# Kernel optimization log

Measured on AMD Instinct MI355X. Metric: run time of the kernel, lower is better.

## Reference

```python
import jax, jax.numpy as jnp
from jax import lax
import numpy as np

D_MODEL = 1024
BATCH = 8
SEQ = 2048
DEPTH = 1
DEC_BATCH = 16
DEC_SEQ = 16
PAST_LEN = 2048

CHUNK = 64
QBLOCK = 128
EPS = 1e-6
NEG_INF = -1e30

GDN_HEADS = 8
GDN_DK = 64
GDN_DV = 64
CONV_W = 4
GDN_QK_DIM = GDN_HEADS * GDN_DK
GDN_V_DIM = GDN_HEADS * GDN_DV
GDN_CONV_DIM = 2 * GDN_QK_DIM + GDN_V_DIM

MLA_HEADS = 8
QK_NOPE = 64
QK_ROPE = 32
QK_HEAD = QK_NOPE + QK_ROPE
V_HEAD = 64
Q_LORA = 384
KV_LORA = 256
ROPE_THETA = 10000.0
MLA_V_DIM = MLA_HEADS * V_HEAD

D_FF = 4 * D_MODEL
ADA_DIM = 6 * D_MODEL

IN_SIZES = (GDN_QK_DIM, GDN_QK_DIM, GDN_V_DIM, GDN_V_DIM, GDN_HEADS, GDN_HEADS,
            Q_LORA, KV_LORA, QK_ROPE, D_MODEL, D_MODEL)
IN_DIM = sum(IN_SIZES)


def rmsnorm(x, g):
    xf = x.astype(jnp.float32)
    y = xf * lax.rsqrt(jnp.mean(xf * xf, axis=-1, keepdims=True) + EPS)
    return (y * g.astype(jnp.float32)).astype(x.dtype)


def l2norm(x):
    xf = x.astype(jnp.float32)
    return xf * lax.rsqrt(jnp.sum(xf * xf, axis=-1, keepdims=True) + EPS)


def split_cols(t, sizes):
    return jnp.split(t, np.cumsum(sizes)[:-1].tolist(), axis=-1)


def rope_tables(pos):
    inv = ROPE_THETA ** (-jnp.arange(0, QK_ROPE, 2, dtype=jnp.float32) / QK_ROPE)
    ang = pos.astype(jnp.float32)[:, None] * inv[None, :]
    return jnp.cos(ang), jnp.sin(ang)


def rope(x, cos, sin):
    x1, x2 = jnp.split(x.astype(jnp.float32), 2, axis=-1)
    return jnp.concatenate([x1 * cos - x2 * sin, x2 * cos + x1 * sin], axis=-1).astype(x.dtype)


def causal_conv_silu(x, buf, w):
    L = x.shape[1]
    xp = jnp.concatenate([buf.astype(x.dtype), x], axis=1)
    y = sum(xp[:, i:i + L, :] * w[i] for i in range(CONV_W))
    return jax.nn.silu(y), xp[:, -(CONV_W - 1):, :]


def to_blocks(t, n, chunk):
    B, L, H = t.shape[:3]
    t = t.reshape((B, n, chunk, H) + t.shape[3:])
    return jnp.moveaxis(t, (1, 3), (0, 2))


def gated_delta_rule(q, k, v, g, beta, state0, chunk):
    B, L, H, DK = q.shape
    DV = v.shape[-1]
    n = L // chunk
    qc, kc, vc = to_blocks(q, n, chunk), to_blocks(k, n, chunk), to_blocks(v, n, chunk)
    gc = jnp.cumsum(to_blocks(g, n, chunk), axis=-1)
    bc = to_blocks(beta, n, chunk)
    idx = jnp.arange(chunk)
    causal = idx[:, None] >= idx[None, :]
    strict = idx[:, None] > idx[None, :]
    gdiff = gc[..., :, None] - gc[..., None, :]
    decay = jnp.where(causal, jnp.exp(jnp.where(causal, gdiff, 0.0)), 0.0)
    kk = jnp.einsum('nbhid,nbhjd->nbhij', kc, kc)
    a_mat = jnp.where(strict, bc[..., :, None] * kk * decay, 0.0) + jnp.eye(chunk, dtype=kk.dtype)
    u = lax.linalg.triangular_solve(a_mat, vc * bc[..., None], left_side=True, lower=True,
                                    unit_diagonal=True)
    w = lax.linalg.triangular_solve(a_mat, kc * (bc * jnp.exp(gc))[..., None], left_side=True,
                                    lower=True, unit_diagonal=True)
    qk = jnp.einsum('nbhid,nbhjd->nbhij', qc, kc) * decay

    def step(s, inp):
        q_i, k_i, u_i, w_i, g_i, qk_i = inp
        v_new = u_i - jnp.einsum('bhck,bhkv->bhcv', w_i, s)
        o_i = (jnp.einsum('bhck,bhkv->bhcv', q_i * jnp.exp(g_i)[..., None], s)
               + jnp.einsum('bhij,bhjv->bhiv', qk_i, v_new))
        g_last = g_i[..., -1:]
        s = (s * jnp.exp(g_last)[..., None]
             + jnp.einsum('bhck,bhcv->bhkv', k_i * jnp.exp(g_last - g_i)[..., None], v_new))
        return s, o_i

    s_final, o = lax.scan(step, state0, (qc, kc, u, w, gc, qk))
    o = jnp.moveaxis(o, (0, 2), (1, 3)).reshape(B, L, H, DV)
    return o, s_final


def gdn_branch(q, k, v, z, a, b, state0, conv0, lw):
    B, L, _ = q.shape
    dt = q.dtype
    qkv, conv_new = causal_conv_silu(jnp.concatenate([q, k, v], axis=-1), conv0, lw['gdn_conv_w'])
    q, k, v = jnp.split(qkv, [GDN_QK_DIM, 2 * GDN_QK_DIM], axis=-1)
    q = l2norm(q.reshape(B, L, GDN_HEADS, GDN_DK)) * (GDN_DK ** -0.5)
    k = l2norm(k.reshape(B, L, GDN_HEADS, GDN_DK))
    v = v.reshape(B, L, GDN_HEADS, GDN_DV).astype(jnp.float32)
    beta = jax.nn.sigmoid(b.astype(jnp.float32))
    g = -jnp.exp(lw['gdn_a_log'].astype(jnp.float32)) * jax.nn.softplus(
        a.astype(jnp.float32) + lw['gdn_dt_bias'].astype(jnp.float32))
    o, state = gated_delta_rule(q, k, v, g, beta, state0.astype(jnp.float32), min(CHUNK, L))
    o = rmsnorm(o, lw['gdn_norm_g']) * jax.nn.silu(z.reshape(B, L, GDN_HEADS, GDN_DV).astype(jnp.float32))
    y = o.reshape(B, L, GDN_V_DIM).astype(dt) @ lw['w_gdn_out']
    return y, state.astype(state0.dtype), conv_new


def mla_queries_and_latents(c_q, c_kv, k_r, pos, lw):
    B, L, _ = c_q.shape
    cos, sin = rope_tables(pos)
    q = (rmsnorm(c_q, lw['mla_q_norm_g']) @ lw['w_uq']).reshape(B, L, MLA_HEADS, QK_HEAD)
    q = jnp.concatenate([q[..., :QK_NOPE], rope(q[..., QK_NOPE:], cos[:, None, :], sin[:, None, :])], axis=-1)
    q = rmsnorm(q, lw['q_head_norm_g'])
    ckv = rmsnorm(c_kv, lw['mla_kv_norm_g'])
    krope = rope(k_r, cos, sin)
    return q, ckv, krope


def mla_expand_kv(ckv, krope, lw):
    B, L, _ = ckv.shape
    kv = (ckv @ lw['w_ukv']).reshape(B, L, MLA_HEADS, QK_NOPE + V_HEAD)
    k_nope, v = kv[..., :QK_NOPE], kv[..., QK_NOPE:]
    k_pe = jnp.broadcast_to(krope[:, :, None, :], (B, L, MLA_HEADS, QK_ROPE))
    k = rmsnorm(jnp.concatenate([k_nope, k_pe.astype(k_nope.dtype)], axis=-1), lw['k_head_norm_g'])
    return k, v


def chunk_causal_attention(q, k, v):
    B, S, H, Dq = q.shape
    nb = S // QBLOCK
    qb = jnp.moveaxis(q.reshape(B, nb, QBLOCK, H, Dq), 1, 0)
    starts = jnp.arange(nb) * QBLOCK
    key_chunk = jnp.arange(S) // CHUNK

    def one_block(args):
        q_blk, start = args
        q_chunk = (start + jnp.arange(QBLOCK)) // CHUNK
        s = jnp.einsum('bqhd,bkhd->bhqk', q_blk, k).astype(jnp.float32) * (QK_HEAD ** -0.5)
        s = jnp.where(key_chunk[None, :] <= q_chunk[:, None], s, NEG_INF)
        p = jax.nn.softmax(s, axis=-1).astype(v.dtype)
        return jnp.einsum('bhqk,bkhd->bqhd', p, v)

    o = lax.map(one_block, (qb, starts))
    return jnp.moveaxis(o, 0, 1).reshape(B, S, H * v.shape[-1])


def full_attention(q, k, v):
    B, Lq, H, _ = q.shape
    s = jnp.einsum('bqhd,bkhd->bhqk', q, k).astype(jnp.float32) * (QK_HEAD ** -0.5)
    p = jax.nn.softmax(s, axis=-1).astype(v.dtype)
    return jnp.einsum('bhqk,bkhd->bqhd', p, v).reshape(B, Lq, H * v.shape[-1])


def trunk_layer(x, c, pos, gdn_state0, gdn_conv0, ckv_past, krope_past, lw):
    mod = (jax.nn.silu(c) @ lw['ada_w'] + lw['ada_b'])[:, None, :]
    shift1, scale1, gate1, shift2, scale2, gate2 = jnp.split(mod, 6, axis=-1)
    h = rmsnorm(x, lw['norm1_g']) * (1.0 + scale1) + shift1
    (q_a, k_a, v_a, z_a, a_a, b_a, c_q, c_kv, k_r, gl_a, gl_b) = split_cols(h @ lw['w_in'], IN_SIZES)
    y_a, gdn_state, gdn_conv = gdn_branch(q_a, k_a, v_a, z_a, a_a, b_a, gdn_state0, gdn_conv0, lw)
    q, ckv_new, krope_new = mla_queries_and_latents(c_q, c_kv, k_r, pos, lw)
    if ckv_past is None:
        k, v = mla_expand_kv(ckv_new, krope_new, lw)
        o_b = chunk_causal_attention(q, k, v)
    else:
        ckv_all = jnp.concatenate([ckv_past.astype(ckv_new.dtype), ckv_new], axis=1)
        krope_all = jnp.concatenate([krope_past.astype(krope_new.dtype), krope_new], axis=1)
        k, v = mla_expand_kv(ckv_all, krope_all, lw)
        o_b = full_attention(q, k, v)
    y_b = o_b @ lw['w_mla_out']
    merged = jax.nn.sigmoid(gl_a) * y_a + jax.nn.sigmoid(gl_b) * y_b
    x = x + gate1 * (merged @ lw['w_o'])
    h2 = rmsnorm(x, lw['norm2_g']) * (1.0 + scale2) + shift2
    x = x + gate2 * (jnp.square(jax.nn.relu(h2 @ lw['w_ff1'])) @ lw['w_ff2'])
    return x, ckv_new, krope_new, gdn_state, gdn_conv


def setup_inputs(seed: int = 0) -> dict:
    key = jax.random.key(seed)
    ks = jax.random.split(key, 28)
    f32 = jnp.float32

    def nrm(k, shape, scale=1.0):
        return jax.random.normal(k, shape, f32) * scale

    def gain(k, shape):
        return 1.0 + 0.02 * jax.random.normal(k, shape, f32)

    dt = jnp.exp(jax.random.uniform(ks[14], (DEPTH, GDN_HEADS), f32, np.log(1e-3), np.log(1e-1)))
    return {
        'x_prompt': nrm(ks[0], (BATCH, SEQ, D_MODEL)),
        'x_sample': nrm(ks[1], (DEC_BATCH, DEC_SEQ, D_MODEL)),
        'c_prompt': nrm(ks[2], (BATCH, D_MODEL)),
        'c_sample': nrm(ks[3], (DEC_BATCH, D_MODEL)),
        'cache_mla_ckv': nrm(ks[4], (DEPTH, DEC_BATCH, PAST_LEN, KV_LORA)),
        'cache_mla_krope': nrm(ks[5], (DEPTH, DEC_BATCH, PAST_LEN, QK_ROPE)),
        'state_gdn': nrm(ks[6], (DEPTH, DEC_BATCH, GDN_HEADS, GDN_DK, GDN_DV), 0.1),
        'state_gdn_conv': nrm(ks[7], (DEPTH, DEC_BATCH, CONV_W - 1, GDN_CONV_DIM)),
        'ada_w': nrm(ks[8], (DEPTH, D_MODEL, ADA_DIM), 0.5 * D_MODEL ** -0.5),
        'ada_b': nrm(ks[9], (DEPTH, ADA_DIM), 0.01),
        'norm1_g': gain(ks[10], (DEPTH, D_MODEL)),
        'w_in': nrm(ks[11], (DEPTH, D_MODEL, IN_DIM), D_MODEL ** -0.5),
        'gdn_conv_w': nrm(ks[12], (DEPTH, CONV_W, GDN_CONV_DIM), CONV_W ** -0.5),
        'gdn_a_log': jnp.log(jax.random.uniform(ks[13], (DEPTH, GDN_HEADS), f32, 1.0, 16.0)),
        'gdn_dt_bias': dt + jnp.log(-jnp.expm1(-dt)),
        'gdn_norm_g': gain(ks[15], (DEPTH, GDN_DV)),
        'w_gdn_out': nrm(ks[16], (DEPTH, GDN_V_DIM, D_MODEL), GDN_V_DIM ** -0.5),
        'mla_q_norm_g': gain(ks[17], (DEPTH, Q_LORA)),
        'w_uq': nrm(ks[18], (DEPTH, Q_LORA, MLA_HEADS * QK_HEAD), Q_LORA ** -0.5),
        'mla_kv_norm_g': gain(ks[19], (DEPTH, KV_LORA)),
        'w_ukv': nrm(ks[20], (DEPTH, KV_LORA, MLA_HEADS * (QK_NOPE + V_HEAD)), KV_LORA ** -0.5),
        'q_head_norm_g': gain(ks[21], (DEPTH, QK_HEAD)),
        'k_head_norm_g': gain(ks[22], (DEPTH, QK_HEAD)),
        'w_mla_out': nrm(ks[23], (DEPTH, MLA_V_DIM, D_MODEL), MLA_V_DIM ** -0.5),
        'w_o': nrm(ks[24], (DEPTH, D_MODEL, D_MODEL), D_MODEL ** -0.5),
        'norm2_g': gain(ks[25], (DEPTH, D_MODEL)),
        'w_ff1': nrm(ks[26], (DEPTH, D_MODEL, D_FF), D_MODEL ** -0.5),
# ... rest of the reference not shown
```

## Files before the change

kernel.hip:

```cpp
#include <hip/hip_runtime.h>
#include <hip/hip_cooperative_groups.h>
#include <cstdio>
#include <cstdint>
namespace cg = cooperative_groups;

#ifndef REP_GEMM
#define REP_GEMM 0x111111111111ull
#endif
#define REPK(k) ((int)((REP_GEMM >> (4 * (k))) & 15))
#ifndef MK_XSYNC
#define MK_XSYNC 0
#endif
#ifndef MK_PHMASK
#define MK_PHMASK 0xFFF
#endif
#ifndef MK_SPLIT
#define MK_SPLIT 0
#endif

#define LAS __attribute__((address_space(3)))
typedef unsigned short bf16_t;
typedef short bf16x8 __attribute__((ext_vector_type(8)));
typedef float f32x4 __attribute__((ext_vector_type(4)));
typedef float f32x2 __attribute__((ext_vector_type(2)));
typedef float f32x16 __attribute__((ext_vector_type(16)));
typedef unsigned u32x4 __attribute__((ext_vector_type(4)));
typedef unsigned u32x2 __attribute__((ext_vector_type(2)));

constexpr int DM = 1024, BP = 8, SP = 2048, BS = 16, SS = 16, PAST = 2048;
constexpr int MP = BP * SP, MS = BS * SS, MR = MP + MS;
constexpr int SKV = PAST + SS;
constexpr int KR = MP + BS * SKV;
constexpr int NIN = 4784, NINP = 4864;
constexpr int DFF = 4096;
constexpr float EPS = 1e-6f;

constexpr size_t O_Y = 0, O_CKVP = 17039360, O_KRP = 21233664, O_STP = 21757952, O_CVP = 22020096,
// ... 14 lines not shown
constexpr size_t WS_WF2 = WS_WF1 + (size_t)4096 * 1024 * 2;
constexpr size_t WS_WEND = WS_WF2 + (size_t)4096 * 1024 * 2;
static_assert(WS_WEND <= 32 * MiB, "weights region");
constexpr size_t WS_H = 32 * MiB;
constexpr size_t WS_CKVROWS = 32 * MiB;
constexpr size_t WS_OMLA = 32 * MiB;
constexpr size_t WS_GQKV = 64 * MiB + 512 * KiB;
constexpr size_t WS_VT = WS_GQKV;
constexpr size_t WS_Z = 113 * MiB + 256 * KiB;
constexpr size_t WS_CQ = 129 * MiB + 512 * KiB;
constexpr size_t WS_CKVRAW = WS_CQ + (size_t)MR * 384 * 2;
constexpr size_t WS_KRRAW = WS_CKVRAW + (size_t)MR * 256 * 2;
constexpr size_t WS_AB = WS_KRRAW + (size_t)MR * 32 * 4;
static_assert(WS_AB + (size_t)MR * 16 * 4 <= 153 * MiB, "small proj outputs");
constexpr size_t WS_PREP = 153 * MiB;
constexpr size_t REC_BYTES = 41024;
static_assert(WS_PREP + (size_t)2048 * REC_BYTES <= 256 * MiB, "prep region");
constexpr size_t WS_KBUF = 153 * MiB;
constexpr size_t WS_QRAW = WS_KBUF + (size_t)KR * 768 * 2;
static_assert(WS_QRAW + (size_t)MR * 768 * 2 <= 256 * MiB, "qraw");
constexpr size_t WS_MERGED = 153 * MiB;
constexpr size_t WS_HID = 64 * MiB + 512 * KiB;
static_assert(WS_HID + (size_t)MR * DFF * 2 <= 256 * MiB, "hid");
constexpr size_t VT_SAMPLE_OFF = (size_t)BP * 8 * 64 * SP;

constexpr int LDS_BYTES = 147456 + 64;
constexpr int CW_BAR = 4096;
constexpr int NPHASE = 12;

__device__ __forceinline__ unsigned cvt_pk_bf16(float lo, float hi) { unsigned r; asm volatile("v_cvt_pk_bf16_f32 %0, %1, %2" : "=v"(r) : "v"(lo), "v"(hi)); return r; }
__device__ __forceinline__ float bflo(unsigned u) { return __uint_as_float(u << 16); }
__device__ __forceinline__ float bfhi(unsigned u) { return __uint_as_float(u & 0xffff0000u); }
__device__ __forceinline__ float bf2f(bf16_t b) { return __uint_as_float((unsigned)b << 16); }
__device__ __forceinline__ bf16_t f2bf(float f) { return (bf16_t)(cvt_pk_bf16(f, 0.f) & 0xffffu); }
__device__ __forceinline__ float wave_sum(float v) {
#pragma unroll
    for (int o = 1; o < 64; o <<= 1) v += __shfl_xor(v, o);
    return v;
}
__device__ __forceinline__ float wave_max(float v) {
#pragma unroll
    for (int o = 1; o < 64; o <<= 1) v = fmaxf(v, __shfl_xor(v, o));
    return v;
}
__device__ __forceinline__ float sigmoidf_(float x) { return 1.f / (1.f + __expf(-x)); }
__device__ __forceinline__ float siluf_(float x) { return x / (1.f + __expf(-x)); }
__device__ __forceinline__ u32x4 pack8(const float* v) { u32x4 w; w.x = cvt_pk_bf16(v[0], v[1]); w.y = cvt_pk_bf16(v[2], v[3]); w.z = cvt_pk_bf16(v[4], v[5]); w.w = cvt_pk_bf16(v[6], v[7]); return w; }
__device__ __forceinline__ int mod_row(int r) { return r < MP ? (r >> 11) : 8 + ((r - MP) >> 4); }

namespace pg8 {
constexpr int BM = 256, BK = 64, HALF = 128, HTB = HALF * BK * 2, STAGE_BYTES = 8 * HTB, NXCD = 8, WGM = 8;
__host__ __device__ __forceinline__ int lds_byte(int r, int c) { const int st = (r >> 4) * 2 + (c >> 5), rr = r & 15, cc = c & 31, ob = rr * 64 + cc * 2; return st * 1024 + (ob ^ (((ob >> 9) & 1) << 5)); }
__host__ __device__ __forceinline__ void stage_rc(int b, int& R, int& C) { const int st = b / 1024, sb = b % 1024, swz = sb ^ (((sb >> 9) & 1) << 5); R = (st >> 1) * 16 + swz / 64; C = (st & 1) * 32 + (swz % 64) / 2; }
__host__ __device__ __forceinline__ int perm32(int rho) { const int n = rho >> 4, i = rho & 15; return 8 * (i >> 2) + 4 * n + (i & 3); }

struct Unit { int pm, pn, sel; };
struct Gemm { const bf16_t* A[2]; const bf16_t* Bt[2]; int lda, ldb, K; };

struct StaticOrder {
    int nM, nN, nwg, G, c, rep;
    __device__ void init(int nM_, int nN_, int G_, int c_, int rep_ = 1) { nM = nM_; nN = nN_; nwg = nM * nN; G = G_; c = c_; rep = rep_; }
    __device__ bool next(int i, Unit& u) const {
        const long L = (long)(i / rep) * G + c; if (L >= nwg) return false;
        int wgid = (int)L; { const int q = nwg / NXCD, r = nwg % NXCD, xcd = wgid % NXCD, off = wgid / NXCD; wgid = (xcd < r ? xcd * (q + 1) : r * (q + 1) + (xcd - r) * q) + off; }
        const int nig = WGM * nN, gid = wgid / nig, fm = gid * WGM, gsz = (nM - fm) < WGM ? (nM - fm) : WGM;
        u.pm = fm + ((wgid % nig) % gsz); u.pn = (wgid % nig) / gsz; u.sel = 0; return true;
    }
};
struct DualOrder {
    StaticOrder S;
    __device__ bool next(int i, Unit& u) const { const bool ok = S.next(i >> 1, u); u.sel = i & 1; return ok; }
};

template <class Epi, class Sched>
__device__ __forceinline__ void gemm_phase(LAS unsigned char* lds, const Gemm g, const Sched& S, const Epi& E) {
    const int tid = threadIdx.x, wid = __builtin_amdgcn_readfirstlane(tid >> 6), lane = tid & 63, wr = wid >> 2, wc = wid & 3, fr = lane & 15, fq = lane >> 4;
    const int K = g.K, nt = K / BK;
    unsigned voffA[2], voffB[2];
#pragma unroll
    for (int i = 0; i < 2; ++i) { int R, C; stage_rc(tid * 16 + i * 8192, R, C); const int Rb = Epi::PERM ? ((R & ~31) + perm32(R & 31)) : R;
        voffA[i] = (unsigned)(R * g.lda + C) * 2u; voffB[i] = (unsigned)(Rb * g.ldb + C) * 2u; }
    const size_t kstep = (size_t)(BK * 2);
    const size_t hstepA = (size_t)HALF * g.lda * 2, hstepB = (size_t)HALF * g.ldb * 2;
    const size_t tstepA = 2 * hstepA, tstepB = 2 * hstepB;
    const unsigned ldsw = (unsigned)wid * 1024u;
    const int aoff = lds_byte(wr * 64 + fr, fq * 8), boff = lds_byte(wc * 32 + fr, fq * 8);
#define PG8_SA(b, h) (((b) * 2 + (h)) * HTB)
#define PG8_SB(b, h) ((4 + (b) * 2 + (h)) * HTB)
#define PG8_STAGE(bufoff, gbase, voff) do { _Pragma("unroll") for (int _i = 0; _i < 2; ++_i) \
        __builtin_amdgcn_global_load_lds((const unsigned*)((const char*)(gbase) + (voff)[_i]), (LAS unsigned*)(lds + (bufoff) + ldsw + _i * 8192), 16, 0, 0); } while (0)
#define PG8_LDA(dst, b, h) do { _Pragma("unroll") for (int m = 0; m < 4; ++m) _Pragma("unroll") for (int k = 0; k < 2; ++k) dst[m][k] = *(const LAS bf16x8*)(lds + PG8_SA(b, h) + aoff + m * 2048 + k * 1024); } while (0)
#define PG8_LDB(dst, b, h) do { _Pragma("unroll") for (int n = 0; n < 2; ++n) _Pragma("unroll") for (int k = 0; k < 2; ++k) dst[n][k] = *(const LAS bf16x8*)(lds + PG8_SB(b, h) + boff + n * 2048 + k * 1024); } while (0)
#define PG8_MMA(ai, bj, At, Bt) do { __builtin_amdgcn_s_setprio(1); _Pragma("unroll") for (int m = 0; m < 4; ++m) _Pragma("unroll") for (int n = 0; n < 2; ++n) _Pragma("unroll") for (int k = 0; k < 2; ++k) \
        acc[ai][bj][m][n] = __builtin_amdgcn_mfma_f32_16x16x32_bf16(Bt[n][k], At[m][k], acc[ai][bj][m][n], 0, 0, 0); __builtin_amdgcn_s_setprio(0); } while (0)
#define PG8_WAIT_V(n) asm volatile("s_waitcnt vmcnt(" #n ")" ::: "memory")
#define PG8_WAIT_L(n) asm volatile("s_waitcnt lgkmcnt(" #n ")" ::: "memory")
#define PG8_BAR __builtin_amdgcn_s_barrier()
#define PG8_SCHED __builtin_amdgcn_sched_barrier(0)
    Unit cur, nxt; int ui = 0;
    if (!S.next(0, cur)) return;
    f32x4 acc[2][2][4][2];
#pragma unroll
    for (int a = 0; a < 2; ++a)
#pragma unroll
        for (int b = 0; b < 2; ++b)
#pragma unroll
            for (int m = 0; m < 4; ++m)
#pragma unroll
                for (int n = 0; n < 2; ++n) acc[a][b][m][n] = (f32x4){0.f, 0.f, 0.f, 0.f};
    bf16x8 At[4][2], B0[2][2], B1[2][2];
    const char* cA = (const char*)(cur.sel ? g.A[1] : g.A[0]) + (size_t)cur.pm * tstepA; const char* cB = (const char*)(cur.sel ? g.Bt[1] : g.Bt[0]) + (size_t)cur.pn * tstepB;
    PG8_STAGE(PG8_SB(0, 0), cB, voffB); PG8_STAGE(PG8_SB(0, 1), cB + hstepB, voffB); PG8_STAGE(PG8_SA(0, 0), cA, voffA); PG8_STAGE(PG8_SA(0, 1), cA + hstepA, voffA);
    if (wr == 1) PG8_BAR;
    PG8_WAIT_V(2); PG8_BAR;
    PG8_STAGE(PG8_SB(1, 0), cB + kstep, voffB); PG8_STAGE(PG8_SA(1, 0), cA + kstep, voffA); PG8_STAGE(PG8_SB(1, 1), cB + hstepB + kstep, voffB);
    PG8_WAIT_V(6); PG8_BAR;
    for (;;) {
        const bool has_next = S.next(ui + 1, nxt);
        const char* nA = has_next ? (const char*)(nxt.sel ? g.A[1] : g.A[0]) + (size_t)nxt.pm * tstepA : cA; const char* nB = has_next ? (const char*)(nxt.sel ? g.Bt[1] : g.Bt[0]) + (size_t)nxt.pn * tstepB : cB;
#pragma unroll 1
        for (int t = 0; t < nt; t += 2) {
            const bool last = (t == nt - 2);
            const char* a1 = cA + (size_t)(t + 1) * kstep;
            const char* a2 = last ? nA : cA + (size_t)(t + 2) * kstep; const char* b2 = last ? nB : cB + (size_t)(t + 2) * kstep;
            const char* a3 = a2 + kstep; const char* b3 = b2 + kstep;
            PG8_LDB(B0, 0, 0); PG8_LDB(B1, 0, 1); PG8_SCHED; PG8_LDA(At, 0, 0); PG8_STAGE(PG8_SA(1, 1), a1 + hstepA, voffA);
            PG8_WAIT_V(8); PG8_WAIT_L(0); PG8_BAR; PG8_MMA(0, 0, At, B0); PG8_MMA(0, 1, At, B1); PG8_BAR; PG8_SCHED;
            PG8_LDA(At, 0, 1); PG8_STAGE(PG8_SB(0, 0), b2, voffB); PG8_STAGE(PG8_SB(0, 1), b2 + hstepB, voffB); PG8_STAGE(PG8_SA(0, 0), a2, voffA);
            PG8_WAIT_V(8); PG8_WAIT_L(0); PG8_BAR; PG8_MMA(1, 0, At, B0); PG8_MMA(1, 1, At, B1); PG8_BAR; PG8_SCHED;
            PG8_LDB(B0, 1, 0); PG8_LDB(B1, 1, 1); PG8_SCHED; PG8_LDA(At, 1, 0); PG8_STAGE(PG8_SA(0, 1), a2 + hstepA, voffA);
            PG8_WAIT_V(8); PG8_WAIT_L(0); PG8_BAR; PG8_MMA(0, 0, At, B0); PG8_MMA(0, 1, At, B1); PG8_BAR; PG8_SCHED;
            PG8_LDA(At, 1, 1); PG8_STAGE(PG8_SB(1, 0), b3, voffB); PG8_STAGE(PG8_SB(1, 1), b3 + hstepB, voffB); PG8_STAGE(PG8_SA(1, 0), a3, voffA);
            PG8_WAIT_V(8); PG8_WAIT_L(0); PG8_BAR; PG8_MMA(1, 0, At, B0); PG8_MMA(1, 1, At, B1); PG8_BAR; PG8_SCHED;
        }
        if (wr == 0) PG8_BAR;
        E(acc, cur, wr, wc, fr, fq);
        if (!has_next) break;
#pragma unroll
        for (int a = 0; a < 2; ++a)
#pragma unroll
            for (int b = 0; b < 2; ++b)
#pragma unroll
// ... 4 lines not shown
        if (wr == 1) PG8_BAR;
    }
    PG8_WAIT_V(0);
    PG8_BAR;
#undef PG8_SA
#undef PG8_SB
#undef PG8_STAGE
#undef PG8_LDA
#undef PG8_LDB
#undef PG8_MMA
#undef PG8_WAIT_V
#undef PG8_WAIT_L
#undef PG8_BAR
#undef PG8_SCHED
}
}
using pg8::Unit;

#define EPI_ARGS const f32x4 (&acc)[2][2][4][2], const Unit& u, int wr, int wc, int fr, int fq
__device__ __forceinline__ u32x4 pack_v(const f32x4 v0, const f32x4 v1) { u32x4 w; w.x = cvt_pk_bf16(v0[0], v0[1]); w.y = cvt_pk_bf16(v0[2], v0[3]); w.z = cvt_pk_bf16(v1[0], v1[1]); w.w = cvt_pk_bf16(v1[2], v1[3]); return w; }

struct EpiProj {
    static constexpr bool PERM = true;
    bf16_t *gqkv, *z, *gl, *ckvraw, *cq; float *krraw, *ab;
    __device__ __forceinline__ void operator()(EPI_ARGS) const {
        const int pn = u.pn; bf16_t* base; int pitch;
        if (pn < 6) { base = gqkv + pn * 256; pitch = 1536; } else if (pn < 8) { base = z + (pn - 6) * 256; pitch = 512; }
        else if (pn < 16) { base = gl + (pn - 8) * 256; pitch = 2048; } else if (pn == 16) { base = ckvraw; pitch = 256; }
        else if (pn == 17) { base = cq; pitch = 384; } else { base = cq + 256; pitch = 384; }
#pragma unroll
        for (int ai = 0; ai < 2; ++ai)
#pragma unroll
            for (int m = 0; m < 4; ++m) { const size_t row = (size_t)u.pm * 256 + ai * 128 + wr * 64 + m * 16 + fr;
#pragma unroll
                for (int bj = 0; bj < 2; ++bj) { const int ct = bj * 128 + wc * 32 + 8 * fq; const f32x4 v0 = acc[ai][bj][m][0], v1 = acc[ai][bj][m][1];
                    if (pn < 18 || bj == 0) { *(u32x4*)(base + row * pitch + ct) = pack_v(v0, v1); }
                    else if (wc == 0) { float* d = krraw + row * 32 + 8 * fq; *(f32x4*)d = v0; *(f32x4*)(d + 4) = v1; }
                    else if (wc == 1 && fq < 2) { float* d = ab + row * 16 + 8 * fq; *(f32x4*)d = v0; *(f32x4*)(d + 4) = v1; }
                } }
    }
};
template <int ACT> struct EpiBf16 {
    static constexpr bool PERM = true;
    bf16_t* O; int ldc;
    __device__ __forceinline__ void operator()(EPI_ARGS) const {
#pragma unroll
        for (int ai = 0; ai < 2; ++ai)
#pragma unroll
            for (int m = 0; m < 4; ++m) { const size_t row = (size_t)u.pm * 256 + ai * 128 + wr * 64 + m * 16 + fr;
#pragma unroll
                for (int bj = 0; bj < 2; ++bj) { const int col = u.pn * 256 + bj * 128 + wc * 32 + 8 * fq; f32x4 v0 = acc[ai][bj][m][0], v1 = acc[ai][bj][m][1];
// ... 32 lines not shown
                bf16_t* d = K + (size_t)R * 768 + head * 96 + 8 * fq;
                *(u32x4*)d = pack8(o0); *(u32x4*)(d + 32) = pack8(o1); *(u32x4*)(d + 64) = pack8(o2); }
    }
};
struct EpiVT {
    static constexpr bool PERM = true;
    bf16_t* VT;
    __device__ __forceinline__ void operator()(EPI_ARGS) const {
        size_t coff[2]; int pitch[2];
#pragma unroll
        for (int bj = 0; bj < 2; ++bj) { const int R0 = u.pn * 256 + bj * 128 + wc * 32 + 8 * fq;
            if (R0 < MP) { coff[bj] = (size_t)(R0 >> 11) * 8 * 64 * SP + (R0 & 2047); pitch[bj] = SP; }
            else { const int q = R0 - MP, s = q / SKV, j = q - s * SKV; coff[bj] = VT_SAMPLE_OFF + (size_t)s * 8 * 64 * SKV + j; pitch[bj] = SKV; } }
#pragma unroll
        for (int ai = 0; ai < 2; ++ai)
#pragma unroll
            for (int m = 0; m < 4; ++m) { const int f = u.pm * 256 + ai * 128 + wr * 64 + m * 16 + fr;
#pragma unroll
                for (int bj = 0; bj < 2; ++bj) *(u32x4*)(VT + coff[bj] + (size_t)f * pitch[bj]) = pack_v(acc[ai][bj][m][0], acc[ai][bj][m][1]); }
    }
};
struct EpiGate {
    static constexpr bool PERM = true;
    bf16_t* merged; const bf16_t* gl;
    __device__ __forceinline__ void operator()(EPI_ARGS) const {
#pragma unroll
        for (int ai = 0; ai < 2; ++ai)
#pragma unroll
            for (int m = 0; m < 4; ++m) { const size_t row = (size_t)u.pm * 256 + ai * 128 + wr * 64 + m * 16 + fr;
#pragma unroll
                for (int bj = 0; bj < 2; ++bj) { const int col = u.pn * 256 + bj * 128 + wc * 32 + 8 * fq; const f32x4 v0 = acc[ai][bj][m][0], v1 = acc[ai][bj][m][1];
                    const u32x4 gw = *(const u32x4*)(gl + row * 2048 + u.sel * 1024 + col);
                    float o[8];
                    o[0] = sigmoidf_(bflo(gw.x)) * v0[0]; o[1] = sigmoidf_(bfhi(gw.x)) * v0[1]; o[2] = sigmoidf_(bflo(gw.y)) * v0[2]; o[3] = sigmoidf_(bfhi(gw.y)) * v0[3];
                    o[4] = sigmoidf_(bflo(gw.z)) * v1[0]; o[5] = sigmoidf_(bfhi(gw.z)) * v1[1]; o[6] = sigmoidf_(bflo(gw.w)) * v1[2]; o[7] = sigmoidf_(bfhi(gw.w)) * v1[3];
                    bf16_t* d = merged + row * 1024 + col;
                    if (u.sel) { const u32x4 t = *(const u32x4*)d;
                        o[0] += bflo(t.x); o[1] += bfhi(t.x); o[2] += bflo(t.y); o[3] += bfhi(t.y); o[4] += bflo(t.z); o[5] += bfhi(t.z); o[6] += bflo(t.w); o[7] += bfhi(t.w); }
                    *(u32x4*)d = pack8(o); } }
    }
};
struct EpiRes {
    static constexpr bool PERM = false;
    const float *bp, *bs; float* out; const float* mod; int goff;
    __device__ __forceinline__ void operator()(EPI_ARGS) const {
#pragma unroll
        for (int ai = 0; ai < 2; ++ai)
#pragma unroll
            for (int m = 0; m < 4; ++m) { const int row = u.pm * 256 + ai * 128 + wr * 64 + m * 16 + fr;
                const float* br = row < MP ? bp + (size_t)row * 1024 : bs + (size_t)(row - MP) * 1024; const float* gr = mod + mod_row(row) * 6144 + goff;
#pragma unroll
                for (int bj = 0; bj < 2; ++bj)
#pragma unroll
                    for (int n = 0; n < 2; ++n) { const int col = u.pn * 256 + bj * 128 + wc * 32 + 16 * n + 4 * fq;
                        const f32x4 b = *(const f32x4*)(br + col), gt = *(const f32x4*)(gr + col);
                        *(f32x4*)(out + (size_t)row * 1024 + col) = b + gt * acc[ai][bj][m][n]; } }
    }
};

struct Args { const float* in[28]; float* out; unsigned char* ws; int ph_lo, ph_hi; };
enum { I_XP = 0, I_XS, I_CP, I_CS, I_CKV, I_CKR, I_ST, I_CONV, I_ADAW, I_ADAB, I_N1G, I_WIN, I_CONVW, I_ALOG, I_DTB, I_GNG, I_WGO, I_QNG, I_WUQ, I_KVNG, I_WUKV,
       I_QHG, I_KHG, I_WMO, I_WO, I_N2G, I_WF1, I_WF2 };

__device__ __forceinline__ int colmap(int which, int n) {
// ... 52 lines not shown
            ((float*)(ws + WS_MOD))[r * 6144 + blockIdx.x * 64 + c] = s; }
        __syncthreads();
    }
    LAS float* scr = (LAS float*)(lds + wave * 8448);
    constexpr int N0 = 16 * 152, N1 = 6 * 24, N2 = 4 * 16, N3 = 4 * 16, N4 = 8 * 32, N5 = 8 * 32, N6 = 16 * 32, N7 = 16 * 128, N8 = 64 * 32;
    constexpr int NT = N0 + N1 + N2 + N3 + N4 + N5 + N6 + N7 + N8;
    const int G = gridDim.x, vw = G > 96 ? ((int)blockIdx.x - 96) * 8 + wave : (int)blockIdx.x * 8 + wave, NW = G > 96 ? (G - 96) * 8 : G * 8;
    if (vw >= 0)
#pragma unroll 1
    for (int it0 = vw; it0 < NT * REPK(0); it0 += NW) {
        int it = it0 % NT;
        if (it < N0) { transpose_item(a.in[I_WIN], 1024, NIN, (bf16_t*)(ws + WS_WIN), scr, 152, 0, it, lane); continue; } it -= N0;
        if (it < N1) { transpose_item(a.in[I_WUQ], 384, 768, (bf16_t*)(ws + WS_WUQ), scr, 24, 1, it, lane); continue; } it -= N1;
        if (it < N2) { transpose_item(a.in[I_WUKV], 256, 1024, (bf16_t*)(ws + WS_WUK), scr, 16, 2, it, lane); continue; } it -= N2;
        if (it < N3) { transpose_item(a.in[I_WUKV], 256, 1024, (bf16_t*)(ws + WS_WUV), scr, 16, 3, it, lane); continue; } it -= N3;
        if (it < N4) { transpose_item(a.in[I_WGO], 512, 1024, (bf16_t*)(ws + WS_WGO), scr, 32, 1, it, lane); continue; } it -= N4;
        if (it < N5) { transpose_item(a.in[I_WMO], 512, 1024, (bf16_t*)(ws + WS_WMO), scr, 32, 1, it, lane); continue; } it -= N5;
        if (it < N6) { transpose_item(a.in[I_WO], 1024, 1024, (bf16_t*)(ws + WS_WO), scr, 32, 1, it, lane); continue; } it -= N6;
        if (it < N7) { transpose_item(a.in[I_WF1], 1024, 4096, (bf16_t*)(ws + WS_WF1), scr, 128, 1, it, lane); continue; } it -= N7;
        transpose_item(a.in[I_WF2], 4096, 1024, (bf16_t*)(ws + WS_WF2), scr, 32, 1, it, lane);
    }
}

__device__ __forceinline__ void norm_rows(const float* xp, const float* xs, const float* g, const float* mod, int shift_off, int scale_off, bf16_t* out, int gw, int lane) {
    for (int r = gw; r < MR; r += 2048) {
        const float* xr = r < MP ? xp + (size_t)r * 1024 : xs + (size_t)(r - MP) * 1024;
        const float* mr = mod + mod_row(r) * 6144;
        f32x4 v[4]; float ss = 0.f;
#pragma unroll
        for (int j = 0; j < 4; ++j) { v[j] = *(const f32x4*)(xr + 4 * (lane + 64 * j)); ss += v[j][0] * v[j][0] + v[j][1] * v[j][1] + v[j][2] * v[j][2] + v[j][3] * v[j][3]; }
        const float rs = rsqrtf(wave_sum(ss) * (1.f / 1024.f) + EPS);
#pragma unroll
        for (int j = 0; j < 4; ++j) { const int col = 4 * (lane + 64 * j);
            const f32x4 gg = *(const f32x4*)(g + col), sc = *(const f32x4*)(mr + scale_off + col), sh = *(const f32x4*)(mr + shift_off + col);
            const f32x4 y = v[j] * rs * gg * (sc + 1.f) + sh;
            u32x2 w; w.x = cvt_pk_bf16(y[0], y[1]); w.y = cvt_pk_bf16(y[2], y[3]);
            *(u32x2*)(out + (size_t)r * 1024 + col) = w; }
    }
}

__device__ __forceinline__ void mla_rows(const Args& a, int gw, int lane) {
    unsigned char* ws = a.ws; float* out = a.out;
    bf16_t* cq = (bf16_t*)(ws + WS_CQ); const bf16_t* ckvraw = (const bf16_t*)(ws + WS_CKVRAW); const float* krraw = (const float*)(ws + WS_KRRAW);
    bf16_t* ckvrows = (bf16_t*)(ws + WS_CKVROWS); const f32x2* rope = (const f32x2*)(ws + WS_ROPE);
    for (int r = gw; r < MR; r += 2048) {
        { float v[8]; float ss = 0.f;
          if (lane < 48) { const u32x4 w = *(const u32x4*)(cq + (size_t)r * 384 + 8 * lane);
              v[0] = bflo(w.x); v[1] = bfhi(w.x); v[2] = bflo(w.y); v[3] = bfhi(w.y); v[4] = bflo(w.z); v[5] = bfhi(w.z); v[6] = bflo(w.w); v[7] = bfhi(w.w);
#pragma unroll
              for (int e = 0; e < 8; ++e) ss += v[e] * v[e]; }
          const float rs = rsqrtf(wave_sum(ss) * (1.f / 384.f) + EPS);
          if (lane < 48) {
#pragma unroll
// ... 495 lines not shown
    const int tid = threadIdx.x, lane = tid & 63, wave = __builtin_amdgcn_readfirstlane(tid >> 6);
    const int c = blockIdx.x, G = gridDim.x, gw = c * 8 + wave;
    unsigned char* ws = a.ws;
    volatile LAS unsigned* bst = (volatile LAS unsigned*)(lds + 147456);
    if (tid < 16) bst[tid] = 0u;
    __syncthreads();
    XcdBarrier xbar = xcd_barrier_post((unsigned*)(ws + WS_CTL) + CW_BAR, bst);
    const int lo = a.ph_lo, hi = a.ph_hi;
    if (hi > 4096) cg::this_grid().sync();
#define IN(k) (((MK_PHMASK >> (k)) & 1) && lo <= (k) && (k) < hi)
#if MK_SPLIT
#define SEAM(k) do { } while (0)
#else
#define SEAM(k) do { if (IN(k) && IN((k) + 1)) xcd_barrier(xbar); } while (0)
#endif
    const bf16_t* H = (const bf16_t*)(ws + WS_H);
    float* mod = (float*)(ws + WS_MOD);
    if (IN(0)) phase0(a, lds, tid, lane, wave);
    SEAM(0);
#if MK_XSYNC && !MK_SPLIT
#pragma unroll 1
    for (int x = 0; x < MK_XSYNC; ++x) cg::this_grid().sync();
#endif
    if (IN(1)) norm_rows(a.in[I_XP], a.in[I_XS], a.in[I_N1G], mod, 0, 1024, (bf16_t*)(ws + WS_H), gw, lane);
    SEAM(1);
    if (IN(2)) { pg8::Gemm g{{H, H}, {(const bf16_t*)(ws + WS_WIN), nullptr}, 1024, 1024, 1024}; pg8::StaticOrder S; S.init(MR / 256, NINP / 256, G, c, REPK(2));
        EpiProj E{(bf16_t*)(ws + WS_GQKV), (bf16_t*)(ws + WS_Z), (bf16_t*)a.out, (bf16_t*)(ws + WS_CKVRAW), (bf16_t*)(ws + WS_CQ), (float*)(ws + WS_KRRAW), (float*)(ws + WS_AB)};
        pg8::gemm_phase(lds, g, S, E); }
    SEAM(2);
    if (IN(3)) { gdn_prep(a, lds, tid); mla_rows(a, gw, lane); misc_p3(a, tid); }
    SEAM(3);
    if (IN(4)) {
#pragma unroll 1
        for (int rep = REPK(4) - 1; rep >= 0; --rep) for (int u = c; u < 192; u += G) { if (u < 64) scan_prompt(a, lds, u, tid, lane, wave, rep == 0); else gdn_sample(a, lds, u - 64, tid, lane, wave, rep == 0); __syncthreads(); } }
    SEAM(4);
    if (IN(5)) {
        { pg8::Gemm g{{(const bf16_t*)(ws + WS_CQ), nullptr}, {(const bf16_t*)(ws + WS_WUQ), nullptr}, 384, 384, 384}; pg8::StaticOrder S; S.init(MR / 256, 3, G, c, REPK(5));
          EpiBf16<0> E{(bf16_t*)(ws + WS_QRAW), 768}; pg8::gemm_phase(lds, g, S, E); }
        { pg8::Gemm g{{(const bf16_t*)(ws + WS_CKVROWS), nullptr}, {(const bf16_t*)(ws + WS_WUK), nullptr}, 256, 256, 256}; pg8::StaticOrder S; S.init(KR / 256, 2, G, (c + G - 195 % G) % G, REPK(5));
          EpiK E{(bf16_t*)(ws + WS_KBUF), a.in[I_KHG], a.out + O_KRP, a.out + O_KRS, a.in[I_CKR]}; pg8::gemm_phase(lds, g, S, E); }
        { pg8::Gemm g{{(const bf16_t*)(ws + WS_WUV), nullptr}, {(const bf16_t*)(ws + WS_CKVROWS), nullptr}, 256, 256, 256}; pg8::StaticOrder S; S.init(2, KR / 256, G, (c + G - 69 % G) % G, REPK(5));
          EpiVT E{(bf16_t*)(ws + WS_VT)}; pg8::gemm_phase(lds, g, S, E); }
    }
    SEAM(5);
    if (IN(6)) attn_phase(a, lds, tid, lane, wave);
    SEAM(6);
    if (IN(7)) { pg8::Gemm g{{(const bf16_t*)(ws + WS_Z), (const bf16_t*)(ws + WS_OMLA)}, {(const bf16_t*)(ws + WS_WGO), (const bf16_t*)(ws + WS_WMO)}, 512, 512, 512};
        pg8::DualOrder S; S.S.init(MR / 256, 4, G, c, REPK(7)); EpiGate E{(bf16_t*)(ws + WS_MERGED), (const bf16_t*)a.out}; pg8::gemm_phase(lds, g, S, E); }
    SEAM(7);
    if (IN(8)) { pg8::Gemm g{{(const bf16_t*)(ws + WS_MERGED), nullptr}, {(const bf16_t*)(ws + WS_WO), nullptr}, 1024, 1024, 1024}; pg8::StaticOrder S; S.init(MR / 256, 4, G, c, REPK(8));
        EpiRes E{a.in[I_XP], a.in[I_XS], a.out, mod, 2048}; pg8::gemm_phase(lds, g, S, E); }
    SEAM(8);
    if (IN(9)) norm_rows(a.out, a.out + (size_t)MP * 1024, a.in[I_N2G], mod, 3072, 4096, (bf16_t*)(ws + WS_H), gw, lane);
    SEAM(9);
    if (IN(10)) { pg8::Gemm g{{H, nullptr}, {(const bf16_t*)(ws + WS_WF1), nullptr}, 1024, 1024, 1024}; pg8::StaticOrder S; S.init(MR / 256, 16, G, c, REPK(10));
        EpiBf16<1> E{(bf16_t*)(ws + WS_HID), DFF}; pg8::gemm_phase(lds, g, S, E); }
    SEAM(10);
    if (IN(11)) { pg8::Gemm g{{(const bf16_t*)(ws + WS_HID), nullptr}, {(const bf16_t*)(ws + WS_WF2), nullptr}, DFF, DFF, DFF}; pg8::StaticOrder S; S.init(MR / 256, 4, G, c);
        EpiRes E{a.out, a.out + (size_t)MP * 1024, a.out, mod, 5120}; pg8::gemm_phase(lds, g, S, E); }
#undef IN
#undef SEAM
}

extern "C" void kernel_launch(void* const* d_in, const int* in_sizes, int n_in, void* d_out, int out_size, void* d_ws, size_t ws_size, hipStream_t stream) {
    static int grid = 0;
    if (grid == 0) {
        int dev = 0, cus = 0, per_cu = 0;
        hipGetDevice(&dev); hipDeviceGetAttribute(&cus, hipDeviceAttributeMultiprocessorCount, dev);
        hipFuncSetAttribute((const void*)mk_fwd, hipFuncAttributeMaxDynamicSharedMemorySize, LDS_BYTES);
        hipOccupancyMaxActiveBlocksPerMultiprocessor(&per_cu, (const void*)mk_fwd, 512, LDS_BYTES);
        if (per_cu < 1) per_cu = 1;
        grid = cus * per_cu; if (grid > 256) grid = 256;
        (void)hipGetLastError();
    }
    hipMemsetAsync((char*)d_ws + WS_CTL, 0, 64 * KiB, stream);
    Args a{};
    for (int i = 0; i < 28; ++i) a.in[i] = (const float*)d_in[i];
    a.out = (float*)d_out; a.ws = (unsigned char*)d_ws;
#if MK_SPLIT
    for (int p = 0; p < NPHASE; ++p) { a.ph_lo = p; a.ph_hi = p + 1; hipLaunchKernelGGL(mk_fwd, dim3(grid), dim3(512), LDS_BYTES, stream, a); }
#else
    a.ph_lo = 0; a.ph_hi = NPHASE;
// ... 6 lines not shown
```

Before: 1.381 ms.

## Split-K the small sample-row tail of the W_o and FF2 GEMMs

The 256 sample rows (one M tile) of the W_o and FF2 GEMMs now run as separate split-K pieces spread across many workgroups, each writing fp32 partials. The partials are reduced later: in the second norm pass for W_o, and in a new final phase 12 for FF2. The aim is to stop one M tile with full K from sitting on a few workgroups at the end of those phases. In exchange it adds an extra grid-wide phase plus partial-buffer traffic. It also adds unused scaffolding for sample gate-logit buffers (EpiGateS, convert_slice).

Result: faster. 1.340 ms (-2.9%).

```diff
diff --git a/kernel.hip b/kernel.hip
--- a/kernel.hip
+++ b/kernel.hip
@@ -12,7 +12,7 @@
 #define MK_XSYNC 0
 #endif
 #ifndef MK_PHMASK
-#define MK_PHMASK 0xFFF
+#define MK_PHMASK 0x1FFF
 #endif
 #ifndef MK_SPLIT
 #define MK_SPLIT 0
@@ -73,11 +73,16 @@
 constexpr size_t WS_MERGED = 153 * MiB;
 constexpr size_t WS_HID = 64 * MiB + 512 * KiB;
 static_assert(WS_HID + (size_t)MR * DFF * 2 <= 256 * MiB, "hid");
+constexpr size_t WS_GLS = 250 * MiB;
+constexpr size_t WS_PART8 = 251 * MiB;
+constexpr size_t WS_PART11 = 196 * MiB;
+constexpr size_t WS_HACC = 251 * MiB;
+constexpr size_t WS_MACC = 255 * MiB;
 constexpr size_t VT_SAMPLE_OFF = (size_t)BP * 8 * 64 * SP;
 
 constexpr int LDS_BYTES = 147456 + 64;
 constexpr int CW_BAR = 4096;
-constexpr int NPHASE = 12;
+constexpr int NPHASE = 13;
 
 __device__ __forceinline__ unsigned cvt_pk_bf16(float lo, float hi) { unsigned r; asm volatile("v_cvt_pk_bf16_f32 %0, %1, %2" : "=v"(r) : "v"(lo), "v"(hi)); return r; }
 __device__ __forceinline__ float bflo(unsigned u) { return __uint_as_float(u << 16); }
@@ -105,22 +110,29 @@
 __host__ __device__ __forceinline__ void stage_rc(int b, int& R, int& C) { const int st = b / 1024, sb = b % 1024, swz = sb ^ (((sb >> 9) & 1) << 5); R = (st >> 1) * 16 + swz / 64; C = (st & 1) * 32 + (swz % 64) / 2; }
 __host__ __device__ __forceinline__ int perm32(int rho) { const int n = rho >> 4, i = rho & 15; return 8 * (i >> 2) + 4 * n + (i & 3); }
 
-struct Unit { int pm, pn, sel; };
+struct Unit { int pm, pn, sel, pk; };
 struct Gemm { const bf16_t* A[2]; const bf16_t* Bt[2]; int lda, ldb, K; };
 
 struct StaticOrder {
     int nM, nN, nwg, G, c, rep;
     __device__ void init(int nM_, int nN_, int G_, int c_, int rep_ = 1) { nM = nM_; nN = nN_; nwg = nM * nN; G = G_; c = c_; rep = rep_; }
-    __device__ bool next(int i, Unit& u) const {
+    __device__ __forceinline__ bool next(int i, Unit& u) const {
         const long L = (long)(i / rep) * G + c; if (L >= nwg) return false;
         int wgid = (int)L; { const int q = nwg / NXCD, r = nwg % NXCD, xcd = wgid % NXCD, off = wgid / NXCD; wgid = (xcd < r ? xcd * (q + 1) : r * (q + 1) + (xcd - r) * q) + off; }
         const int nig = WGM * nN, gid = wgid / nig, fm = gid * WGM, gsz = (nM - fm) < WGM ? (nM - fm) : WGM;
-        u.pm = fm + ((wgid % nig) % gsz); u.pn = (wgid % nig) / gsz; u.sel = 0; return true;
+        u.pm = fm + ((wgid % nig) % gsz); u.pn = (wgid % nig) / gsz; u.sel = 0; u.pk = 0; return true;
+    }
+};
+struct PieceOrder {
+    int npn, nks, G, c, stride, npieces, klen;
+    __device__ __forceinline__ bool next(int i, Unit& u) const {
+        if (i != 0 || (c % stride) != 0) return false; const int L = c / stride; if (L >= npieces) return false;
+        u.pm = 64; u.pn = L % npn; const int r = L / npn; u.pk = (r % nks) * klen; u.sel = r / nks; return true;
     }
 };
 struct DualOrder {
     StaticOrder S;
-    __device__ bool next(int i, Unit& u) const { const bool ok = S.next(i >> 1, u); u.sel = i & 1; return ok; }
+    __device__ __forceinline__ bool next(int i, Unit& u) const { const bool ok = S.next(i >> 1, u); u.sel = i & 1; return ok; }
 };
 
 template <class Epi, class Sched>
@@ -160,7 +172,7 @@
 #pragma unroll
                 for (int n = 0; n < 2; ++n) acc[a][b][m][n] = (f32x4){0.f, 0.f, 0.f, 0.f};
     bf16x8 At[4][2], B0[2][2], B1[2][2];
-    const char* cA = (const char*)(cur.sel ? g.A[1] : g.A[0]) + (size_t)cur.pm * tstepA; const char* cB = (const char*)(cur.sel ? g.Bt[1] : g.Bt[0]) + (size_t)cur.pn * tstepB;
+    const char* cA = (const char*)(cur.sel ? g.A[1] : g.A[0]) + (size_t)cur.pm * tstepA + (size_t)cur.pk * 2; const char* cB = (const char*)(cur.sel ? g.Bt[1] : g.Bt[0]) + (size_t)cur.pn * tstepB + (size_t)cur.pk * 2;
     PG8_STAGE(PG8_SB(0, 0), cB, voffB); PG8_STAGE(PG8_SB(0, 1), cB + hstepB, voffB); PG8_STAGE(PG8_SA(0, 0), cA, voffA); PG8_STAGE(PG8_SA(0, 1), cA + hstepA, voffA);
     if (wr == 1) PG8_BAR;
     PG8_WAIT_V(2); PG8_BAR;
@@ -168,7 +180,7 @@
     PG8_WAIT_V(6); PG8_BAR;
     for (;;) {
         const bool has_next = S.next(ui + 1, nxt);
-        const char* nA = has_next ? (const char*)(nxt.sel ? g.A[1] : g.A[0]) + (size_t)nxt.pm * tstepA : cA; const char* nB = has_next ? (const char*)(nxt.sel ? g.Bt[1] : g.Bt[0]) + (size_t)nxt.pn * tstepB : cB;
+        const char* nA = has_next ? (const char*)(nxt.sel ? g.A[1] : g.A[0]) + (size_t)nxt.pm * tstepA + (size_t)nxt.pk * 2 : cA; const char* nB = has_next ? (const char*)(nxt.sel ? g.Bt[1] : g.Bt[0]) + (size_t)nxt.pn * tstepB + (size_t)nxt.pk * 2 : cB;
 #pragma unroll 1
         for (int t = 0; t < nt; t += 2) {
             const bool last = (t == nt - 2);
@@ -219,11 +231,11 @@
 
 struct EpiProj {
     static constexpr bool PERM = true;
-    bf16_t *gqkv, *z, *gl, *ckvraw, *cq; float *krraw, *ab;
+    bf16_t *gqkv, *z, *gl, *gls, *ckvraw, *cq; float *krraw, *ab;
     __device__ __forceinline__ void operator()(EPI_ARGS) const {
         const int pn = u.pn; bf16_t* base; int pitch;
         if (pn < 6) { base = gqkv + pn * 256; pitch = 1536; } else if (pn < 8) { base = z + (pn - 6) * 256; pitch = 512; }
-        else if (pn < 16) { base = gl + (pn - 8) * 256; pitch = 2048; } else if (pn == 16) { base = ckvraw; pitch = 256; }
+        else if (pn < 16) { base = (u.pm == 64 ? gls - (size_t)MP * 2048 : gl) + (pn - 8) * 256; pitch = 2048; } else if (pn == 16) { base = ckvraw; pitch = 256; }
         else if (pn == 17) { base = cq; pitch = 384; } else { base = cq + 256; pitch = 384; }
 #pragma unroll
         for (int ai = 0; ai < 2; ++ai)
@@ -302,7 +314,7 @@
 };
 struct EpiGate {
     static constexpr bool PERM = true;
-    bf16_t* merged; const bf16_t* gl;
+    bf16_t* merged; const bf16_t* gl; const bf16_t* gls;
     __device__ __forceinline__ void operator()(EPI_ARGS) const {
 #pragma unroll
         for (int ai = 0; ai < 2; ++ai)
@@ -310,7 +322,7 @@
             for (int m = 0; m < 4; ++m) { const size_t row = (size_t)u.pm * 256 + ai * 128 + wr * 64 + m * 16 + fr;
 #pragma unroll
                 for (int bj = 0; bj < 2; ++bj) { const int col = u.pn * 256 + bj * 128 + wc * 32 + 8 * fq; const f32x4 v0 = acc[ai][bj][m][0], v1 = acc[ai][bj][m][1];
-                    const u32x4 gw = *(const u32x4*)(gl + row * 2048 + u.sel * 1024 + col);
+                    const u32x4 gw = *(const u32x4*)((u.pm == 64 ? gls - (size_t)MP * 2048 : gl) + row * 2048 + u.sel * 1024 + col);
                     float o[8];
                     o[0] = sigmoidf_(bflo(gw.x)) * v0[0]; o[1] = sigmoidf_(bfhi(gw.x)) * v0[1]; o[2] = sigmoidf_(bflo(gw.y)) * v0[2]; o[3] = sigmoidf_(bfhi(gw.y)) * v0[3];
                     o[4] = sigmoidf_(bflo(gw.z)) * v1[0]; o[5] = sigmoidf_(bfhi(gw.z)) * v1[1]; o[6] = sigmoidf_(bflo(gw.w)) * v1[2]; o[7] = sigmoidf_(bfhi(gw.w)) * v1[3];
@@ -320,6 +332,47 @@
                     *(u32x4*)d = pack8(o); } }
     }
 };
+struct EpiGateS {
+    static constexpr bool PERM = true;
+    float* macc; const bf16_t* gls;
+    __device__ __forceinline__ void operator()(EPI_ARGS) const {
+#pragma unroll
+        for (int ai = 0; ai < 2; ++ai)
+#pragma unroll
+            for (int m = 0; m < 4; ++m) { const size_t r = ai * 128 + wr * 64 + m * 16 + fr;
+#pragma unroll
+                for (int bj = 0; bj < 2; ++bj) { const int col = u.pn * 256 + bj * 128 + wc * 32 + 8 * fq; const f32x4 v0 = acc[ai][bj][m][0], v1 = acc[ai][bj][m][1];
+                    const u32x4 gw = *(const u32x4*)(gls + r * 2048 + u.sel * 1024 + col); float* d = macc + r * 1024 + col;
+                    unsafeAtomicAdd(d + 0, sigmoidf_(bflo(gw.x)) * v0[0]); unsafeAtomicAdd(d + 1, sigmoidf_(bfhi(gw.x)) * v0[1]); unsafeAtomicAdd(d + 2, sigmoidf_(bflo(gw.y)) * v0[2]); unsafeAtomicAdd(d + 3, sigmoidf_(bfhi(gw.y)) * v0[3]);
+                    unsafeAtomicAdd(d + 4, sigmoidf_(bflo(gw.z)) * v1[0]); unsafeAtomicAdd(d + 5, sigmoidf_(bfhi(gw.z)) * v1[1]); unsafeAtomicAdd(d + 6, sigmoidf_(bflo(gw.w)) * v1[2]); unsafeAtomicAdd(d + 7, sigmoidf_(bfhi(gw.w)) * v1[3]); } }
+    }
+};
+struct EpiAtom {
+    static constexpr bool PERM = false;
+    float* dst; int ld; const float* mod; int goff, klen;
+    __device__ __forceinline__ void operator()(EPI_ARGS) const {
+#pragma unroll
+        for (int ai = 0; ai < 2; ++ai)
+#pragma unroll
+            for (int m = 0; m < 4; ++m) { const int r = ai * 128 + wr * 64 + m * 16 + fr;
+#pragma unroll
+                for (int bj = 0; bj < 2; ++bj)
+#pragma unroll
+                    for (int n = 0; n < 2; ++n) { const int col = u.pn * 256 + bj * 128 + wc * 32 + 16 * n + 4 * fq;
+                        f32x4 v = acc[ai][bj][m][n]; if (mod) v = v * *(const f32x4*)(mod + (8 + (r >> 4)) * 6144 + goff + col);
+                        *(f32x4*)(dst + (size_t)(u.pk / klen) * (MS * 1024) + (size_t)r * ld + col) = v; } }
+    }
+};
+__device__ __forceinline__ void convert_slice(const float* acc, int ld, bf16_t* dst, int k0, bool relu2, int tid) {
+    for (int i = tid; i < 256 * 32; i += 512) { const int r = i >> 5, c8 = i & 31;
+        f32x4 v0 = *(const f32x4*)(acc + (size_t)r * ld + k0 + 8 * c8), v1 = *(const f32x4*)(acc + (size_t)r * ld + k0 + 8 * c8 + 4);
+        if (relu2) {
+#pragma unroll
+            for (int e = 0; e < 4; ++e) { const float a = fmaxf(v0[e], 0.f), b = fmaxf(v1[e], 0.f); v0[e] = a * a; v1[e] = b * b; } }
+        *(u32x4*)(dst + (size_t)r * ld + k0 + 8 * c8) = pack_v(v0, v1); }
+    asm volatile("s_waitcnt vmcnt(0)" ::: "memory");
+    __syncthreads();
+}
 struct EpiRes {
     static constexpr bool PERM = false;
     const float *bp, *bs; float* out; const float* mod; int goff;
@@ -418,13 +471,18 @@
     }
 }
 
-__device__ __forceinline__ void norm_rows(const float* xp, const float* xs, const float* g, const float* mod, int shift_off, int scale_off, bf16_t* out, int gw, int lane) {
+__device__ __forceinline__ void norm_rows(const float* xp, const float* xs, const float* g, const float* mod, int shift_off, int scale_off, bf16_t* out, int gw, int lane, const float* part, float* ys) {
     for (int r = gw; r < MR; r += 2048) {
         const float* xr = r < MP ? xp + (size_t)r * 1024 : xs + (size_t)(r - MP) * 1024;
         const float* mr = mod + mod_row(r) * 6144;
         f32x4 v[4]; float ss = 0.f;
 #pragma unroll
-        for (int j = 0; j < 4; ++j) { v[j] = *(const f32x4*)(xr + 4 * (lane + 64 * j)); ss += v[j][0] * v[j][0] + v[j][1] * v[j][1] + v[j][2] * v[j][2] + v[j][3] * v[j][3]; }
+        for (int j = 0; j < 4; ++j) { v[j] = *(const f32x4*)(xr + 4 * (lane + 64 * j));
+            if (part && r >= MP) {
+#pragma unroll
+                for (int k = 0; k < 4; ++k) v[j] += *(const f32x4*)(part + (size_t)k * (MS * 1024) + (size_t)(r - MP) * 1024 + 4 * (lane + 64 * j));
+                *(f32x4*)(ys + (size_t)(r - MP) * 1024 + 4 * (lane + 64 * j)) = v[j]; }
+            ss += v[j][0] * v[j][0] + v[j][1] * v[j][1] + v[j][2] * v[j][2] + v[j][3] * v[j][3]; }
         const float rs = rsqrtf(wave_sum(ss) * (1.f / 1024.f) + EPS);
 #pragma unroll
         for (int j = 0; j < 4; ++j) { const int col = 4 * (lane + 64 * j);
@@ -966,10 +1024,10 @@
 #pragma unroll 1
     for (int x = 0; x < MK_XSYNC; ++x) cg::this_grid().sync();
 #endif
-    if (IN(1)) norm_rows(a.in[I_XP], a.in[I_XS], a.in[I_N1G], mod, 0, 1024, (bf16_t*)(ws + WS_H), gw, lane);
+    if (IN(1)) norm_rows(a.in[I_XP], a.in[I_XS], a.in[I_N1G], mod, 0, 1024, (bf16_t*)(ws + WS_H), gw, lane, nullptr, nullptr);
     SEAM(1);
     if (IN(2)) { pg8::Gemm g{{H, H}, {(const bf16_t*)(ws + WS_WIN), nullptr}, 1024, 1024, 1024}; pg8::StaticOrder S; S.init(MR / 256, NINP / 256, G, c, REPK(2));
-        EpiProj E{(bf16_t*)(ws + WS_GQKV), (bf16_t*)(ws + WS_Z), (bf16_t*)a.out, (bf16_t*)(ws + WS_CKVRAW), (bf16_t*)(ws + WS_CQ), (float*)(ws + WS_KRRAW), (float*)(ws + WS_AB)};
+        EpiProj E{(bf16_t*)(ws + WS_GQKV), (bf16_t*)(ws + WS_Z), (bf16_t*)a.out, (bf16_t*)(ws + WS_GLS), (bf16_t*)(ws + WS_CKVRAW), (bf16_t*)(ws + WS_CQ), (float*)(ws + WS_KRRAW), (float*)(ws + WS_AB)};
         pg8::gemm_phase(lds, g, S, E); }
     SEAM(2);
     if (IN(3)) { gdn_prep(a, lds, tid); mla_rows(a, gw, lane); misc_p3(a, tid); }
@@ -990,18 +1048,28 @@
     if (IN(6)) attn_phase(a, lds, tid, lane, wave);
     SEAM(6);
     if (IN(7)) { pg8::Gemm g{{(const bf16_t*)(ws + WS_Z), (const bf16_t*)(ws + WS_OMLA)}, {(const bf16_t*)(ws + WS_WGO), (const bf16_t*)(ws + WS_WMO)}, 512, 512, 512};
-        pg8::DualOrder S; S.S.init(MR / 256, 4, G, c, REPK(7)); EpiGate E{(bf16_t*)(ws + WS_MERGED), (const bf16_t*)a.out}; pg8::gemm_phase(lds, g, S, E); }
+        pg8::DualOrder S; S.S.init(MR / 256, 4, G, c, REPK(7)); EpiGate E{(bf16_t*)(ws + WS_MERGED), (const bf16_t*)a.out, (const bf16_t*)(ws + WS_GLS)}; pg8::gemm_phase(lds, g, S, E); }
     SEAM(7);
-    if (IN(8)) { pg8::Gemm g{{(const bf16_t*)(ws + WS_MERGED), nullptr}, {(const bf16_t*)(ws + WS_WO), nullptr}, 1024, 1024, 1024}; pg8::StaticOrder S; S.init(MR / 256, 4, G, c, REPK(8));
-        EpiRes E{a.in[I_XP], a.in[I_XS], a.out, mod, 2048}; pg8::gemm_phase(lds, g, S, E); }
+    if (IN(8)) { pg8::Gemm g{{(const bf16_t*)(ws + WS_MERGED), nullptr}, {(const bf16_t*)(ws + WS_WO), nullptr}, 1024, 1024, 1024}; pg8::StaticOrder S; S.init(MP / 256, 4, G, c, REPK(8));
+        EpiRes E{a.in[I_XP], a.in[I_XS], a.out, mod, 2048}; pg8::gemm_phase(lds, g, S, E);
+        pg8::PieceOrder P{4, 4, G, c, 16, 16, 256};
+        pg8::Gemm gs{{(const bf16_t*)(ws + WS_MERGED), nullptr}, {(const bf16_t*)(ws + WS_WO), nullptr}, 1024, 1024, 256}; EpiAtom Es{(float*)(ws + WS_PART8), 1024, mod, 2048, 256}; pg8::gemm_phase(lds, gs, P, Es); }
     SEAM(8);
-    if (IN(9)) norm_rows(a.out, a.out + (size_t)MP * 1024, a.in[I_N2G], mod, 3072, 4096, (bf16_t*)(ws + WS_H), gw, lane);
+    if (IN(9)) norm_rows(a.out, a.in[I_XS], a.in[I_N2G], mod, 3072, 4096, (bf16_t*)(ws + WS_H), gw, lane, (const float*)(ws + WS_PART8), a.out + (size_t)MP * 1024);
     SEAM(9);
     if (IN(10)) { pg8::Gemm g{{H, nullptr}, {(const bf16_t*)(ws + WS_WF1), nullptr}, 1024, 1024, 1024}; pg8::StaticOrder S; S.init(MR / 256, 16, G, c, REPK(10));
         EpiBf16<1> E{(bf16_t*)(ws + WS_HID), DFF}; pg8::gemm_phase(lds, g, S, E); }
     SEAM(10);
-    if (IN(11)) { pg8::Gemm g{{(const bf16_t*)(ws + WS_HID), nullptr}, {(const bf16_t*)(ws + WS_WF2), nullptr}, DFF, DFF, DFF}; pg8::StaticOrder S; S.init(MR / 256, 4, G, c);
-        EpiRes E{a.out, a.out + (size_t)MP * 1024, a.out, mod, 5120}; pg8::gemm_phase(lds, g, S, E); }
+    if (IN(11)) { pg8::Gemm g{{(const bf16_t*)(ws + WS_HID), nullptr}, {(const bf16_t*)(ws + WS_WF2), nullptr}, DFF, DFF, DFF}; pg8::StaticOrder S; S.init(MP / 256, 4, G, c);
+        EpiRes E{a.out, a.out + (size_t)MP * 1024, a.out, mod, 5120}; pg8::gemm_phase(lds, g, S, E);
+        pg8::PieceOrder P{4, 8, G, c, 8, 32, 512};
+        pg8::Gemm gs{{(const bf16_t*)(ws + WS_HID), nullptr}, {(const bf16_t*)(ws + WS_WF2), nullptr}, DFF, DFF, 512}; EpiAtom Es{(float*)(ws + WS_PART11), 1024, mod, 5120, 512}; pg8::gemm_phase(lds, gs, P, Es); }
+    SEAM(11);
+    if (IN(12)) {
+        for (int i = c * 512 + tid; i < MS * 256; i += G * 512) { f32x4 v = ((const f32x4*)(a.out + (size_t)MP * 1024))[i];
+#pragma unroll
+            for (int k = 0; k < 8; ++k) v += ((const f32x4*)(ws + WS_PART11))[(size_t)k * (MS * 256) + i];
+            ((f32x4*)(a.out + (size_t)MP * 1024))[i] = v; } }
 #undef IN
 #undef SEAM
 }
```
